# Performance work log

Measured on AMD Instinct MI355X. Metric: run time of the kernel, lower is better.

Reference implementation:

```python
import jax
import jax.numpy as jnp
from jax import lax

D_MODEL = 1024
BATCH = 1
SEQ = 16384
DEPTH = 4
DEC_BATCH = 32
DEC_SEQ = 64

CHUNK = 64
N_MIXERS = 3
N_LAYERS_A = (DEPTH + 2) // 3
N_LAYERS_B = (DEPTH + 1) // 3
N_LAYERS_C = DEPTH // 3
RMS_EPS = 1e-6
D_FF = (8 * D_MODEL + 3 * 256 - 1) // (3 * 256) * 256

A_HEAD = 64
A_HEADS = D_MODEL // A_HEAD
A_DECAY_LORA = 64
A_AAA_LORA = 64
A_GATE_LORA = 128
A_LNX_EPS = 64e-5

B_HEADS = 4
B_DK = D_MODEL // (2 * B_HEADS)
B_DV = D_MODEL // B_HEADS
B_GATE_LORA = 16
B_GATE_TAU = 16.0

C_HEADS = 8
C_DK = D_MODEL // C_HEADS
C_DV = D_MODEL // C_HEADS
C_CONV = 4
C_QKV = C_HEADS * (2 * C_DK + C_DV)


def rms_norm(x, g):
    xf = x.astype(jnp.float32)
    y = xf * lax.rsqrt(jnp.mean(xf * xf, axis=-1, keepdims=True) + RMS_EPS)
    return (y * g.astype(jnp.float32)).astype(x.dtype)


def gated_head_norm(o, gain, gate):
    on = o * lax.rsqrt(jnp.mean(o * o, axis=-1, keepdims=True) + RMS_EPS) * gain
    return on.reshape(gate.shape) * jax.nn.silu(gate)


def swiglu_ffn(x, w_in, w_out):
    gate, up = jnp.split(x @ w_in, 2, axis=-1)
    return (jax.nn.silu(gate) * up) @ w_out


def rwkv7_mix(x, shift_prev, wkv_prev, mu, w0, w1, w2, a0, a1, a2, g1, g2,
              k_k, k_a, r_k, w_rkv, w_o, lnx_w, lnx_b):
    B, T, D = x.shape
    H, N = A_HEADS, A_HEAD
    xf = x.astype(jnp.float32)
    x_prev = jnp.concatenate([shift_prev.astype(jnp.float32)[:, None, :], xf[:, :-1]], axis=1)
    xx = x_prev - xf
    xr, xw, xk, xv, xa, xg = (xf + xx * mu[i] for i in range(6))
    r = xr @ w_rkv[0]
    k = xk @ w_rkv[1]
    v = xv @ w_rkv[2]
    log_rate = -jax.nn.softplus(-(w0 + jnp.tanh(xw @ w1) @ w2)) - 0.5
    decay = jnp.exp(-jnp.exp(log_rate))
    a = jax.nn.sigmoid(a0 + (xa @ a1) @ a2)
    g = jax.nn.sigmoid(xg @ g1) @ g2
    heads = lambda t: t.reshape(B, T, H, N)
    kk = heads(k * k_k)
    kk = kk * lax.rsqrt(jnp.maximum(jnp.sum(kk * kk, axis=-1, keepdims=True), 1e-24))
    k_mod = heads(k * (1.0 + (a - 1.0) * k_a))
    r_h, v_h, w_h, a_h = heads(r), heads(v), heads(decay), heads(a)

    def step(S, inp):
        r_t, w_t, k_t, v_t, kk_t, a_t = inp
        S = (S * w_t[:, :, None, :]
             - jnp.einsum("bhvk,bhk->bhv", S, kk_t)[..., None] * (kk_t * a_t)[:, :, None, :]
             + v_t[..., None] * k_t[:, :, None, :])
        return S, jnp.einsum("bhvk,bhk->bhv", S, r_t)

    xs = tuple(jnp.moveaxis(t, 1, 0) for t in (r_h, w_h, k_mod, v_h, kk, a_h))
    S_fin, o = lax.scan(step, wkv_prev.astype(jnp.float32), xs)
    o = jnp.moveaxis(o, 0, 1)
    mean = jnp.mean(o, axis=-1, keepdims=True)
    var = jnp.mean(jnp.square(o - mean), axis=-1, keepdims=True)
    o = ((o - mean) * lax.rsqrt(var + A_LNX_EPS)).reshape(B, T, D) * lnx_w + lnx_b
    bonus = (jnp.sum(r_h * k_mod * r_k, axis=-1, keepdims=True) * v_h).reshape(B, T, D)
    y = ((o + bonus) * g) @ w_o
    return y.astype(x.dtype), x[:, -1], S_fin.astype(x.dtype)


def _blocks(t, C):
    B, T, H = t.shape[:3]
    return jnp.moveaxis(t.reshape(B, T // C, C, H, *t.shape[3:]), 3, 2)


def gla_chunked(q, k, v, gk, S0, C):
    B, T, H, DV = v.shape
    q, k, v, gk = (_blocks(t, C) for t in (q, k, v, gk))
    b = jnp.cumsum(gk, axis=-2)
    b_last = b[..., -1:, :]
    q_t = q * jnp.exp(b)
    k_t = k * jnp.exp(-b)
    k_hat = k * jnp.exp(b_last - b)
    incl = jnp.tril(jnp.ones((C, C), dtype=bool))
    A = jnp.where(incl, jnp.einsum("bnhik,bnhjk->bnhij", q_t, k_t), 0.0)
    o_intra = jnp.einsum("bnhij,bnhjv->bnhiv", A, v)
    kv_chunk = jnp.einsum("bnhjk,bnhjv->bnhkv", k_hat, v)
    chunk_decay = jnp.exp(b_last[..., 0, :])

    def step(S, inp):
        q_c, d_c, kv_c = inp
        return S * d_c[..., None] + kv_c, jnp.einsum("bhik,bhkv->bhiv", q_c, S)

    xs = tuple(jnp.moveaxis(t, 1, 0) for t in (q_t, chunk_decay, kv_chunk))
    S_fin, o_inter = lax.scan(step, S0, xs)
    o = o_intra + jnp.moveaxis(o_inter, 0, 1)
    return jnp.moveaxis(o, 2, 3).reshape(B, T, H, DV), S_fin


def gla_mix(x, kv_prev, w_in, w_a1, w_a2, b_a, onorm, w_o):
    B, T, _ = x.shape
    H, DK, DV = B_HEADS, B_DK, B_DV
    xf = x.astype(jnp.float32)
    q, k, v, gate = jnp.split(xf @ w_in, [H * DK, 2 * H * DK, 2 * H * DK + H * DV], axis=-1)
    gk = jax.nn.log_sigmoid((xf @ w_a1) @ w_a2 + b_a) / B_GATE_TAU
    o, S = gla_chunked(q.reshape(B, T, H, DK) * DK ** -0.5, k.reshape(B, T, H, DK),
                       v.reshape(B, T, H, DV), gk.reshape(B, T, H, DK),
                       kv_prev.astype(jnp.float32), min(CHUNK, T))
    y = gated_head_norm(o, onorm, gate) @ w_o
    return y.astype(x.dtype), S.astype(x.dtype)


def gdn_chunked(q, k, v, g, beta, S0, C):
    B, T, H, DV = v.shape
    q, k, v, g, beta = (_blocks(t, C) for t in (q, k, v, g, beta))
    gc = jnp.cumsum(g, axis=-1)
    incl = jnp.tril(jnp.ones((C, C), dtype=bool))
    strict = jnp.tril(jnp.ones((C, C), dtype=bool), -1)
    decay = jnp.where(incl, jnp.exp(jnp.where(incl, gc[..., :, None] - gc[..., None, :], 0.0)), 0.0)
    k_beta = k * beta[..., None]
    L = jnp.where(strict, jnp.einsum("bnhik,bnhjk->bnhij", k_beta, k) * decay, 0.0)
    rhs = jnp.concatenate([v * beta[..., None], k_beta * jnp.exp(gc)[..., None]], axis=-1)
    sol = lax.linalg.triangular_solve(jnp.eye(C, dtype=L.dtype) + L, rhs,
                                      left_side=True, lower=True, unit_diagonal=True)
    u, w = sol[..., :DV], sol[..., DV:]
    attn_qk = jnp.einsum("bnhik,bnhjk->bnhij", q, k) * decay
    q_dec = q * jnp.exp(gc)[..., None]
    k_dec = k * jnp.exp(gc[..., -1:] - gc)[..., None]
    chunk_decay = jnp.exp(gc[..., -1])

    def step(S, inp):
        q_c, k_c, u_c, w_c, a_c, d_c = inp
        v_new = u_c - jnp.einsum("bhik,bhkv->bhiv", w_c, S)
        o_c = jnp.einsum("bhik,bhkv->bhiv", q_c, S) + jnp.einsum("bhij,bhjv->bhiv", a_c, v_new)
        S = S * d_c[..., None, None] + jnp.einsum("bhjk,bhjv->bhkv", k_c, v_new)
        return S, o_c

    xs = tuple(jnp.moveaxis(t, 1, 0) for t in (q_dec, k_dec, u, w, attn_qk, chunk_decay))
    S_fin, o = lax.scan(step, S0, xs)
    o = jnp.moveaxis(o, 0, 1)
    return jnp.moveaxis(o, 2, 3).reshape(B, T, H, DV), S_fin


def gdn_mix(x, conv_prev, kv_prev, w_in, conv_w, a_log, dt_bias, onorm, w_o):
    B, T, _ = x.shape
    H, DK, DV = C_HEADS, C_DK, C_DV
    xf = x.astype(jnp.float32)
    qkv, z, b_raw, a_raw = jnp.split(xf @ w_in, [C_QKV, C_QKV + H * DV, C_QKV + H * DV + H], axis=-1)
    padded = jnp.concatenate([conv_prev.astype(jnp.float32), qkv], axis=1)
    conv = padded[:, 0:T] * conv_w[0]
    for i in range(1, C_CONV):
        conv = conv + padded[:, i:i + T] * conv_w[i]
    q, k, v = jnp.split(jax.nn.silu(conv), [H * DK, 2 * H * DK], axis=-1)
    l2 = lambda t: t * lax.rsqrt(jnp.sum(t * t, axis=-1, keepdims=True) + 1e-6)
    q = l2(q.reshape(B, T, H, DK)) * DK ** -0.5
    k = l2(k.reshape(B, T, H, DK))
    v = v.reshape(B, T, H, DV)
    beta = jax.nn.sigmoid(b_raw)
    g = -jnp.exp(a_log) * jax.nn.softplus(a_raw + dt_bias)
    o, S = gdn_chunked(q, k, v, g, beta, kv_prev.astype(jnp.float32), min(CHUNK, T))
    y = gated_head_norm(o, onorm, z) @ w_o
    return y.astype(x.dtype), padded[:, -(C_CONV - 1):].astype(x.dtype), S.astype(x.dtype)


def trunk(x, a_shift, a_wkv, b_kv, c_conv, c_kv, norm_mix, norm_ffn, norm_final,
          ffn_w_in, ffn_w_out, pa, pb, pc):
    out_a_shift, out_a_wkv, out_b_kv, out_c_conv, out_c_kv = [], [], [], [], []
    for i in range(DEPTH):
        j = i // N_MIXERS
        h = rms_norm(x, norm_mix[i])
        if i % N_MIXERS == 0:
            y, s_shift, s_wkv = rwkv7_mix(h, a_shift[j], a_wkv[j], *(p[j] for p in pa))
            out_a_shift.append(s_shift)
            out_a_wkv.append(s_wkv)
        elif i % N_MIXERS == 1:
            y, s_kv = gla_mix(h, b_kv[j], *(p[j] for p in pb))
            out_b_kv.append(s_kv)
        else:
            y, s_conv, s_kv = gdn_mix(h, c_conv[j], c_kv[j], *(p[j] for p in pc))
            out_c_conv.append(s_conv)
            out_c_kv.append(s_kv)
        x = x + y
        x = x + swiglu_ffn(rms_norm(x, norm_ffn[i]), ffn_w_in[i], ffn_w_out[i])
    return (rms_norm(x, norm_final), jnp.stack(out_a_shift), jnp.stack(out_a_wkv),
            jnp.stack(out_b_kv), jnp.stack(out_c_conv), jnp.stack(out_c_kv))


def setup_inputs(seed: int = 0) -> dict:
    key = jax.random.key(seed)
    keys = iter(jax.random.split(key, 64))

    def nrm(shape, scale):
        return jax.random.normal(next(keys), shape, jnp.float32) * scale

    def unif(shape, lo, hi):
        return jax.random.uniform(next(keys), shape, jnp.float32, lo, hi)

    D, F = D_MODEL, D_FF
    NA, NB, NCL = N_LAYERS_A, N_LAYERS_B, N_LAYERS_C
    return {
        "x_prompt": nrm((BATCH, SEQ, D), 1.0),
        "x_sample": nrm((DEC_BATCH, DEC_SEQ, D), 1.0),
        "state_a_shift": nrm((NA, DEC_BATCH, D), 1.0),
        "state_a_wkv": nrm((NA, DEC_BATCH, A_HEADS, A_HEAD, A_HEAD), 0.5),
        "state_b_kv": nrm((NB, DEC_BATCH, B_HEADS, B_DK, B_DV), 1.0),
        "state_c_conv": nrm((NCL, DEC_BATCH, C_CONV - 1, C_QKV), 1.0),
        "state_c_kv": nrm((NCL, DEC_BATCH, C_HEADS, C_DK, C_DV), 0.1),
        "norm_mix": 1.0 + nrm((DEPTH, D), 0.02),
        "norm_ffn": 1.0 + nrm((DEPTH, D), 0.02),
        "norm_final": 1.0 + nrm((D,), 0.02),
        "ffn_w_in": nrm((DEPTH, D, 2 * F), D ** -0.5),
        "ffn_w_out": nrm((DEPTH, F, D), F ** -0.5),
        "a_mu": unif((NA, 6, D), 0.0, 1.0),
        "a_w0": unif((NA, D), -6.0, -1.0),
# ... rest of the reference not shown
```

## Files before the change

### kernel.hip

```cpp
#include <hip/hip_runtime.h>
#include <hip/hip_cooperative_groups.h>
#include <cstdio>
#include <cstdint>
namespace cg = cooperative_groups;

typedef unsigned short bf16;
typedef __attribute__((ext_vector_type(8))) short bf16x8;
typedef __attribute__((ext_vector_type(4))) short bf16x4;
typedef __attribute__((ext_vector_type(4))) float f32x4;
typedef __attribute__((ext_vector_type(4))) unsigned u32x4;
typedef __attribute__((ext_vector_type(2))) unsigned u32x2;

#define DEVI __device__ __forceinline__

constexpr int Dm = 1024, FF = 2816, MT = 18432, MPR = 16384, NSS = 32, NCHUNK = 288, NPCH = 256;
constexpr size_t SLOT = (size_t)MT * 1024 * 2;
constexpr size_t WS_L1 = 8 * SLOT;
constexpr size_t WS_SM = WS_L1 + (size_t)MT * 256 * 2;
constexpr size_t WS_GAM = WS_SM + (size_t)MT * 16 * 4;
constexpr size_t WS_W = WS_GAM + (size_t)NCHUNK * 1024 * 4;
constexpr size_t W_FIN = 0, W_FOUT = 5767168, W_MIX = 8650752;
constexpr size_t WS_SINK = WS_W + (size_t)14200000 * 2 - 64;
constexpr size_t WS_BAR = WS_W + (size_t)14200000 * 2;
constexpr size_t WS_TOTAL = WS_BAR + 16384;
// ... 168 lines not shown
    if (n < 64) { v = *(const float4*)(w1 + kk * 64 + n); m = mu[1 * 1024 + kk]; }
    else if (n < 128) { v = *(const float4*)(a1 + kk * 64 + n - 64); m = mu[4 * 1024 + kk]; }
    else { v = *(const float4*)(g1 + kk * 128 + n - 128); m = mu[5 * 1024 + kk]; }
    float s = (k < 1024) ? (1.f - m) : m;
    return make_float4(v.x * s, v.y * s, v.z * s, v.w * s); } };
struct CvGlaIn { const float *win, *wa1;
  DEVI float4 operator()(int k, int n) const {
    if (n < 3072) return *(const float4*)(win + (size_t)k * 3072 + n);
    if (n < 3088) return *(const float4*)(wa1 + k * 16 + n - 3072);
    return make_float4(0, 0, 0, 0); } };

template <int TYPE>
DEVI void phase_norm(const P& p, int layer, int j, bool from_input, bool copy_x) {
  const int lane = threadIdx.x & 63, wave = threadIdx.x >> 6;
  const float* g = PIN(7) + layer * 1024;
  float* xres = POUT;
  bf16 *h = slot(p, 0), *hs = slot(p, 1), *xr = slot(p, 2), *xk = slot(p, 3), *xv = slot(p, 4);
  const float* mu = PIN(12) + (size_t)j * 6 * 1024;
  for (int row = blockIdx.x * 4 + wave; row < MT; row += gridDim.x * 4) {
    auto src = [&](int r) -> const float* {
      if (from_input) return r < MPR ? PIN(0) + (size_t)r * 1024 : PIN(1) + (size_t)(r - MPR) * 1024;
      return xres + (size_t)r * 1024; };
    const float* xp = src(row);
    float4 xv4[4]; float ss = 0.f;
#pragma unroll
    for (int i = 0; i < 4; ++i) { xv4[i] = *(const float4*)(xp + i * 256 + lane * 4); ss += xv4[i].x * xv4[i].x + xv4[i].y * xv4[i].y + xv4[i].z * xv4[i].z + xv4[i].w * xv4[i].w; }
    ss = wsum(ss);
    const float rstd = rsqrtf(ss * (1.f / 1024.f) + 1e-6f);
    if (copy_x) {
#pragma unroll
      for (int i = 0; i < 4; ++i) *(float4*)(xres + (size_t)row * 1024 + i * 256 + lane * 4) = xv4[i];
    }
    float hv[16];
#pragma unroll
    for (int i = 0; i < 4; ++i) { float4 gg = *(const float4*)(g + i * 256 + lane * 4);
      hv[i * 4 + 0] = xv4[i].x * rstd * gg.x; hv[i * 4 + 1] = xv4[i].y * rstd * gg.y; hv[i * 4 + 2] = xv4[i].z * rstd * gg.z; hv[i * 4 + 3] = xv4[i].w * rstd * gg.w; }
#pragma unroll
    for (int i = 0; i < 4; ++i) *(uint2*)(h + (size_t)row * 1024 + i * 256 + lane * 4) = make_uint2(pack2(hv[i * 4], hv[i * 4 + 1]), pack2(hv[i * 4 + 2], hv[i * 4 + 3]));
    if constexpr (TYPE == 0) {
      const bool is_p = row < MPR; const int tt = is_p ? row : ((row - MPR) & 63); const int b = is_p ? 0 : ((row - MPR) >> 6);
      float hp[16];
      if (tt == 0) {
        if (is_p) {
#pragma unroll
          for (int i = 0; i < 16; ++i) hp[i] = 0.f;
        } else {
          const float* sp = PIN(2) + ((size_t)j * NSS + b) * 1024;
#pragma unroll
          for (int i = 0; i < 4; ++i) { float4 v = *(const float4*)(sp + i * 256 + lane * 4); hp[i * 4] = v.x; hp[i * 4 + 1] = v.y; hp[i * 4 + 2] = v.z; hp[i * 4 + 3] = v.w; }
        }
      } else {
        const float* pp = src(row - 1); float4 pv[4]; float s2 = 0.f;
#pragma unroll
        for (int i = 0; i < 4; ++i) { pv[i] = *(const float4*)(pp + i * 256 + lane * 4); s2 += pv[i].x * pv[i].x + pv[i].y * pv[i].y + pv[i].z * pv[i].z + pv[i].w * pv[i].w; }
        s2 = wsum(s2); const float r2 = rsqrtf(s2 * (1.f / 1024.f) + 1e-6f);
#pragma unroll
        for (int i = 0; i < 4; ++i) { float4 gg = *(const float4*)(g + i * 256 + lane * 4);
          hp[i * 4] = pv[i].x * r2 * gg.x; hp[i * 4 + 1] = pv[i].y * r2 * gg.y; hp[i * 4 + 2] = pv[i].z * r2 * gg.z; hp[i * 4 + 3] = pv[i].w * r2 * gg.w; }
      }
#pragma unroll
      for (int i = 0; i < 4; ++i) {
        const int col = i * 256 + lane * 4; const size_t o = (size_t)row * 1024 + col;
        float4 m0 = *(const float4*)(mu + 0 * 1024 + col), m2 = *(const float4*)(mu + 2 * 1024 + col), m3 = *(const float4*)(mu + 3 * 1024 + col);
        const float mm0[4] = {m0.x, m0.y, m0.z, m0.w}, mm2[4] = {m2.x, m2.y, m2.z, m2.w}, mm3[4] = {m3.x, m3.y, m3.z, m3.w};
        float a[4], bb[4], c[4];
#pragma unroll
        for (int e = 0; e < 4; ++e) { float hh = hv[i * 4 + e], xx = hp[i * 4 + e] - hh; a[e] = hh + xx * mm0[e]; bb[e] = hh + xx * mm2[e]; c[e] = hh + xx * mm3[e]; }
        *(uint2*)(hs + o) = make_uint2(pack2(hp[i * 4], hp[i * 4 + 1]), pack2(hp[i * 4 + 2], hp[i * 4 + 3]));
        *(uint2*)(xr + o) = make_uint2(pack2(a[0], a[1]), pack2(a[2], a[3]));
        *(uint2*)(xk + o) = make_uint2(pack2(bb[0], bb[1]), pack2(bb[2], bb[3]));
        *(uint2*)(xv + o) = make_uint2(pack2(c[0], c[1]), pack2(c[2], c[3]));
      }
      if (is_p ? (row == MPR - 1) : (tt == 63)) {
        float* o = POUT + (is_p ? O_ASH_P + (size_t)j * 1024 : O_ASH_S + ((size_t)j * NSS + b) * 1024);
#pragma unroll
        for (int i = 0; i < 4; ++i) *(float4*)(o + i * 256 + lane * 4) = make_float4(hv[i * 4], hv[i * 4 + 1], hv[i * 4 + 2], hv[i * 4 + 3]);
      }
    }
  }
}

DEVI void phase_rms(const float* x, const float* g, bf16* dst, float* fdst) {
  const int lane = threadIdx.x & 63, wave = threadIdx.x >> 6;
  for (int row = blockIdx.x * 4 + wave; row < MT; row += gridDim.x * 4) {
    const float* xp = x + (size_t)row * 1024; float4 v[4]; float ss = 0.f;
#pragma unroll
    for (int i = 0; i < 4; ++i) { v[i] = *(const float4*)(xp + i * 256 + lane * 4); ss += v[i].x * v[i].x + v[i].y * v[i].y + v[i].z * v[i].z + v[i].w * v[i].w; }
    ss = wsum(ss); const float r = rsqrtf(ss * (1.f / 1024.f) + 1e-6f);
#pragma unroll
    for (int i = 0; i < 4; ++i) { float4 gg = *(const float4*)(g + i * 256 + lane * 4);
      float a = v[i].x * r * gg.x, b = v[i].y * r * gg.y, c = v[i].z * r * gg.z, d = v[i].w * r * gg.w;
      if (dst) *(uint2*)(dst + (size_t)row * 1024 + i * 256 + lane * 4) = make_uint2(pack2(a, b), pack2(c, d));
      else *(float4*)(fdst + (size_t)row * 1024 + i * 256 + lane * 4) = make_float4(a, b, c, d); }
  }
}

DEVI void phase_gdn_conv(const P& p) {
  const bf16* qkv = slot(p, 1); const float* cw = PIN(35); const float* cst = PIN(5);
  const int tid = threadIdx.x, lane = tid & 63;
  for (int item = blockIdx.x; item < MT * 3; item += gridDim.x) {
    const int row = item / 3, sec = item % 3, ch = sec * 1024 + tid * 4;
    const bool is_p = row < MPR; const int tt = is_p ? row : ((row - MPR) & 63); const int b = is_p ? 0 : ((row - MPR) >> 6);
    float acc[4] = {0.f, 0.f, 0.f, 0.f};
#pragma unroll
    for (int i = 0; i < 4; ++i) {
      const int pt = tt + i;
      float4 w = *(const float4*)(cw + i * 3072 + ch); float x[4];
      if (pt >= 3) { uint2 u = *(const uint2*)(qkv + (size_t)(row + i - 3) * 3072 + ch);
        x[0] = bf2f(u.x & 0xffff); x[1] = bf2f(u.x >> 16); x[2] = bf2f(u.y & 0xffff); x[3] = bf2f(u.y >> 16); }
      else if (!is_p) { float4 s = *(const float4*)(cst + ((size_t)b * 3 + pt) * 3072 + ch); x[0] = s.x; x[1] = s.y; x[2] = s.z; x[3] = s.w; }
      else { x[0] = x[1] = x[2] = x[3] = 0.f; }
      acc[0] += x[0] * w.x; acc[1] += x[1] * w.y; acc[2] += x[2] * w.z; acc[3] += x[3] * w.w;
    }
#pragma unroll
    for (int e = 0; e < 4; ++e) acc[e] = silu(acc[e]);
    if (sec < 2) {
      float ss = acc[0] * acc[0] + acc[1] * acc[1] + acc[2] * acc[2] + acc[3] * acc[3];
#pragma unroll
      for (int o = 16; o > 0; o >>= 1) ss += __shfl_xor(ss, o);
      float r = rsqrtf(ss + 1e-6f) * (sec == 0 ? 0.08838834764831845f : 1.f);
#pragma unroll
      for (int e = 0; e < 4; ++e) acc[e] *= r;
    }
    (void)lane;
    *(uint2*)(slot(p, 5 + sec) + (size_t)row * 1024 + tid * 4) = make_uint2(pack2(acc[0], acc[1]), pack2(acc[2], acc[3]));
  }
}

DEVI void mm_strip(const bf16* At, const bf16* Bt, f32x4 (&acc)[4], int wave, int lane) {
  const int lr = lane & 15, quad = lane >> 4;
#pragma unroll
  for (int ks = 0; ks < 2; ++ks) {
    bf16x8 a = *(const bf16x8*)(At + (wave * 16 + lr) * 72 + ks * 32 + quad * 8);
#pragma unroll
    for (int nb = 0; nb < 4; ++nb) {
      bf16x8 b = *(const bf16x8*)(Bt + (nb * 16 + lr) * 72 + ks * 32 + quad * 8);
      acc[nb] = __builtin_amdgcn_mfma_f32_16x16x32_bf16(a, b, acc[nb], 0, 0, 0);
    }
  }
}
DEVI void zero4(f32x4 (&a)[4]) {
#pragma unroll
  for (int i = 0; i < 4; ++i) a[i] = (f32x4){0.f, 0.f, 0.f, 0.f};
}

template <int CW> DEVI size_t cont_off(int r, int s, int LD) { const int idx = r * 64 + s; return (size_t)(idx / CW) * LD + (idx % CW); }

template <int TYPE>
DEVI void phase_prep(const P& p, int j, char* smem) {
  constexpr int NH = TYPE == 0 ? 16 : (TYPE == 1 ? 4 : 8);
  constexpr int DK = TYPE == 0 ? 64 : 128;
  constexpr int DV = TYPE == 0 ? 64 : (TYPE == 1 ? 256 : 128);
  constexpr bool LOW = TYPE != 1;
  constexpr int KT = 256 / DK, TPT = 64 / KT, DKH = DK / 64, DVH = DV / 64;
  constexpr int LDQ = TYPE == 1 ? 512 : 1024;
  bf16* X0 = (bf16*)smem; bf16* X1 = X0 + 4608; bf16* Y0 = X1 + 4608; bf16* Y1 = Y0 + 4608;
  float* Lb = (float*)smem;
  bf16* LkT = (bf16*)(smem + 16384); bf16* Ak = LkT + 4608; bf16* nAb = Ak + 4608;
  bf16* M1 = (bf16*)smem;
  bf16* Tt = (bf16*)(smem + 44032); bf16* St1 = Tt + 4608; bf16* St2 = St1 + 4608;
  if (TYPE == 1) { Y0 = (bf16*)(smem + 9216); Ak = (bf16*)(smem + 18432); St1 = (bf16*)(smem + 27648); }
  float* lgL = (float*)(smem + 36864);
  float* tot = (float*)(smem + 71680);
  float* sc_beta = (float*)(smem + 73728);
  float* sc_eg = sc_beta + 64; float* sc_lg = sc_eg + 64; float* sc_g = sc_lg + 64;

  bf16 *Aq, *Akk, *Av, *Ald = nullptr, *Aa = nullptr, *Oq, *Okt, *Ovt, *Ow = nullptr, *Obt = nullptr, *Ool, *Ou0 = nullptr;
  if (TYPE == 0) { Aq = slot(p, 5); Akk = slot(p, 6); Av = slot(p, 7); Ald = slot(p, 2); Aa = slot(p, 3);
    Oq = Aq; Okt = Akk; Ovt = Av; Ow = Ald; Obt = Aa; Ool = slot(p, 0); Ou0 = slot(p, 1); }
  else if (TYPE == 1) { Aq = slot(p, 1); Akk = slot(p, 1) + (size_t)MT * 512; Av = slot(p, 2); Oq = Aq; Okt = Akk; Ovt = Av; Ool = slot(p, 4); }
  else { Aq = slot(p, 5); Akk = slot(p, 6); Av = slot(p, 7); Oq = Aq; Okt = Akk; Ovt = Av; Ow = slot(p, 1); Obt = slot(p, 2); Ool = slot(p, 3); Ou0 = slot(p, 0); }
  float* sm = (float*)(PWS + WS_SM);
  float* gam = (float*)(PWS + WS_GAM);

  for (int item = blockIdx.x; item < NCHUNK * NH; item += gridDim.x) {
    const int c = item / NH, h = item % NH;
    const size_t rb = (size_t)c * 64;
    int tid = threadIdx.x; asm volatile("" : "+v"(tid));
    const int lane = tid & 63, wave = tid >> 6, lr = lane & 15, quad = lane >> 4;
    const int k = tid % DK, tg = tid / DK;
    const int vv = tid & 63, tgv = tid >> 6;
    unsigned qP[TPT / 2], ktP[TPT / 2], kapP[(TYPE == 0) ? TPT / 2 : 1], bvP[(TYPE == 0) ? TPT / 2 : 1];
    float lg[(TYPE == 0) ? TPT : 1], ldv[(TYPE == 0) ? TPT : 1];
    unsigned vP[DVH][8];
    auto lo16 = [](unsigned w) { return __uint_as_float(w << 16); };
    auto hi16 = [](unsigned w) { return __uint_as_float(w & 0xffff0000u); };
#define GETP(arr, e) (((e) & 1) ? hi16(arr[(e) >> 1]) : lo16(arr[(e) >> 1]))
#pragma unroll
    for (int vh = 0; vh < DVH; ++vh)
#pragma unroll
      for (int e = 0; e < 8; ++e) {
        const bf16 a = Av[(rb + tgv * 16 + 2 * e) * 1024 + h * DV + vh * 64 + vv], b = Av[(rb + tgv * 16 + 2 * e + 1) * 1024 + h * DV + vh * 64 + vv];
        vP[vh][e] = (unsigned)a | ((unsigned)b << 16);
        asm volatile("" : "+v"(vP[vh][e]));
      }
    if constexpr (TYPE == 2) {
      if (tid < 64) {
        const float a_log = PIN(36)[h], dtb = PIN(37)[h];
        const float braw = sm[(rb + tid) * 16 + h], araw = sm[(rb + tid) * 16 + 8 + h];
        const float gt = -__expf(a_log) * softplus(araw + dtb);
        sc_beta[tid] = sigm(braw); sc_eg[tid] = __expf(gt); sc_g[tid] = gt;
        float cs = gt;
#pragma unroll
        for (int o = 1; o < 64; o <<= 1) { float n = __shfl_up(cs, o); if (lane >= o) cs += n; }
        sc_lg[tid] = cs;
      }
      __syncthreads();
    }
    if constexpr (TYPE == 0) {
      const float k_k = PIN(21)[j * 1024 + h * 64 + k], k_a = PIN(22)[j * 1024 + h * 64 + k], r_k = PIN(23)[j * 1024 + h * 64 + k];
      float run = 0.f;
#pragma unroll
      for (int e2 = 0; e2 < TPT / 2; ++e2) {
        float qq[2], ka[2], kq[2], bq[2];
#pragma unroll
        for (int u = 0; u < 2; ++u) {
          const int e = e2 * 2 + u;
          const size_t o = (rb + tg * TPT + e) * 1024 + h * 64 + k;
          const float r = bf2f(Aq[o]), kr = bf2f(Akk[o]), av = bf2f(Aa[o]), l = bf2f(Ald[o]);
          const float kk = kr * k_k;
          const float inv = rsqrtf(fmaxf(wsum(kk * kk), 1e-24f));
          qq[u] = r; ka[u] = kk * inv; kq[u] = kr * (1.f + (av - 1.f) * k_a); bq[u] = ka[u] * av; ldv[e] = l;
          const float bo = wsum(r * kq[u] * r_k);
          if (lane == 0) sm[(rb + tg * TPT + e) * 16 + h] = bo;
          run += l; lg[e] = run;
        }
        qP[e2] = pack2(qq[0], qq[1]); kapP[e2] = pack2(ka[0], ka[1]); ktP[e2] = pack2(kq[0], kq[1]); bvP[e2] = pack2(bq[0], bq[1]);
        asm volatile("" : "+v"(qP[e2]), "+v"(kapP[e2]), "+v"(ktP[e2]), "+v"(bvP[e2]));
      }
      tot[tg * 128 + k] = run;
    } else if constexpr (TYPE == 1) {
      float w2[16];
#pragma unroll
      for (int i = 0; i < 16; ++i) w2[i] = PIN(30)[i * 512 + h * 128 + k];
      const float ba = PIN(31)[h * 128 + k];
      float run = 0.f;
#pragma unroll
      for (int e = 0; e < TPT; ++e) {
        const size_t row = rb + tg * TPT + e;
        float s = ba;
#pragma unroll
        for (int i = 0; i < 16; ++i) s += sm[row * 16 + i] * w2[i];
        const float gk = (fminf(s, 0.f) - log1pf(__expf(-fabsf(s)))) * (1.f / 16.f);
        run += gk; lgL[(tg * TPT + e) * 128 + k] = run;
        __builtin_amdgcn_sched_barrier(0);
      }
#pragma unroll
      for (int e2 = 0; e2 < TPT / 2; ++e2) {
        const size_t row = rb + tg * TPT + 2 * e2;
        qP[e2] = (unsigned)Aq[row * 512 + h * 128 + k] | ((unsigned)Aq[(row + 1) * 512 + h * 128 + k] << 16);
        ktP[e2] = (unsigned)Akk[row * 512 + h * 128 + k] | ((unsigned)Akk[(row + 1) * 512 + h * 128 + k] << 16);
        asm volatile("" : "+v"(qP[e2]), "+v"(ktP[e2]));
      }
      tot[tg * 128 + k] = run;
    } else {
#pragma unroll
      for (int e2 = 0; e2 < TPT / 2; ++e2) {
        const size_t o = (rb + tg * TPT + 2 * e2) * 1024 + h * 128 + k;
        qP[e2] = (unsigned)Aq[o] | ((unsigned)Aq[o + 1024] << 16);
        ktP[e2] = (unsigned)Akk[o] | ((unsigned)Akk[o + 1024] << 16);
        asm volatile("" : "+v"(qP[e2]), "+v"(ktP[e2]));
      }
    }
    __syncthreads();
    float lgC;
    if constexpr (TYPE == 2) { lgC = sc_lg[63]; }
    else {
      float off = 0.f, all = 0.f;
#pragma unroll
      for (int g2 = 0; g2 < KT; ++g2) { const float tv = tot[g2 * 128 + k]; all += tv; if (g2 < tg) off += tv; }
      if constexpr (TYPE == 0) {
#pragma unroll
        for (int e = 0; e < TPT; ++e) lg[e] += off;
      } else {
#pragma unroll
        for (int e = 0; e < TPT; ++e) lgL[(tg * TPT + e) * 128 + k] += off;
      }
      lgC = all;
    }
#define QV(e) GETP(qP, e)
#define LGV(e, t) ((TYPE == 2) ? sc_lg[t] : ((TYPE == 1) ? lgL[(t) * 128 + k] : lg[(TYPE == 0) ? (e) : 0]))
#define LPREV(e, t) ((TYPE == 0) ? (lg[(TYPE == 0) ? (e) : 0] - ldv[(TYPE == 0) ? (e) : 0]) : (sc_lg[t] - sc_g[t]))
#define KTV(e, t) ((TYPE == 2) ? (sc_beta[t] * GETP(ktP, e)) : GETP(ktP, e))
#define KAPV(e, t) ((TYPE == 2) ? GETP(ktP, e) : GETP(kapP, (TYPE == 0) ? (e) : 0))
#define BVV(e, t) ((TYPE == 2) ? (sc_beta[t] * sc_eg[t] * GETP(ktP, e)) : GETP(bvP, (TYPE == 0) ? (e) : 0))
    f32x4 sacc[LOW ? 4 : 1][4];
#pragma unroll
    for (int a = 0; a < (LOW ? 4 : 1); ++a) zero4(sacc[a]);
#pragma unroll
    for (int kh = 0; kh < DKH; ++kh) {
      if (k / 64 == kh) {
        const int kk = k & 63;
#pragma unroll
        for (int e = 0; e < TPT; ++e) {
          const int t = tg * TPT + e;
          if constexpr (TYPE == 2) {
            X0[t * 72 + kk] = f2bf(QV(e)); Y0[t * 72 + kk] = f2bf(KTV(e, t));
            X1[t * 72 + kk] = f2bf(KAPV(e, t)); Y1[t * 72 + kk] = f2bf(BVV(e, t));
          } else {
            const float lgt = LGV(e, t);
            const float el = __expf(lgt), eml = __expf(-lgt);
            X0[t * 72 + kk] = f2bf(QV(e) * el);
            Y0[t * 72 + kk] = f2bf(KTV(e, t) * eml);
            if constexpr (LOW) {
              X1[t * 72 + kk] = f2bf(KAPV(e, t) * __expf(LPREV(e, t)));
              Y1[t * 72 + kk] = f2bf(BVV(e, t) * eml);
            }
          }
          __builtin_amdgcn_sched_barrier(0);
        }
      }
      __syncthreads();
      mm_strip(X0, Y0, sacc[0], wave, lane);
      if constexpr (LOW) { mm_strip(X0, Y1, sacc[1], wave, lane); mm_strip(X1, Y0, sacc[2], wave, lane); mm_strip(X1, Y1, sacc[3], wave, lane); }
      __syncthreads();
    }
#pragma unroll
    for (int nb = 0; nb < 4; ++nb)
#pragma unroll
      for (int jj = 0; jj < 4; ++jj) {
        const int t = wave * 16 + quad * 4 + jj, s = nb * 16 + lr;
        float da = 1.f, dl = 1.f;
        if constexpr (TYPE == 2) { const float dd = sc_lg[t] - sc_lg[s]; da = __expf(fminf(dd, 0.f)); dl = __expf(fminf(dd - sc_g[t], 0.f)); }
        Ak[t * 72 + s] = f2bf(s <= t ? sacc[0][nb][jj] * da : 0.f);
        if constexpr (LOW) {
          nAb[t * 72 + s] = f2bf(s <= t ? -sacc[1][nb][jj] * da : 0.f);
          LkT[s * 72 + t] = f2bf(s < t ? sacc[2][nb][jj] * dl : 0.f);
          Lb[t * 64 + (s & 3) * 16 + (s >> 2)] = s < t ? sacc[3][nb][jj] * dl : 0.f;
        }
      }
    __syncthreads();
    f32x4 acc[4];
    if constexpr (LOW) {
      {
        const int q = lane & 3, jc = wave * 16 + (lane >> 2);
        float xr[16];
#pragma unroll
        for (int i = 0; i < 16; ++i) xr[i] = 0.f;
#pragma unroll
        for (int t = 0; t < 64; ++t) {
          float s = 0.f;
          const float* Lr = Lb + t * 64 + q * 16;
#pragma unroll
          for (int i = 0; i < (t + 3) / 4; ++i) s += Lr[i] * xr[i];
          s += __shfl_xor(s, 1); s += __shfl_xor(s, 2);
          s = ((t == jc) ? 1.f : 0.f) - s;
          xr[t >> 2] = (q == (t & 3)) ? s : xr[t >> 2];
          if (q == 0) Tt[t * 72 + jc] = f2bf(s);
          __builtin_amdgcn_sched_barrier(0);
        }
      }
      __syncthreads();
      zero4(acc); mm_strip(Tt, LkT, acc, wave, lane);
#pragma unroll
      for (int nb = 0; nb < 4; ++nb)
#pragma unroll
        for (int jj = 0; jj < 4; ++jj) M1[(wave * 16 + quad * 4 + jj) * 72 + nb * 16 + lr] = f2bf(acc[nb][jj]);
      __syncthreads();
    }
#pragma unroll
    for (int vh = 0; vh < DVH; ++vh) {
#pragma unroll
      for (int e = 0; e < 8; ++e) *(unsigned*)(St1 + vv * 72 + tgv * 16 + 2 * e) = vP[vh][e];
      __syncthreads();
      if constexpr (LOW) {
        zero4(acc); mm_strip(M1, St1, acc, wave, lane);
#pragma unroll
        for (int nb = 0; nb < 4; ++nb)
#pragma unroll
          for (int jj = 0; jj < 4; ++jj) {
            const int t = wave * 16 + quad * 4 + jj, col = nb * 16 + lr; const bf16 u = f2bf(acc[nb][jj]);
            St2[col * 72 + t] = u;
          }
#pragma unroll
        for (int nb = 0; nb < 4; ++nb)
          *(uint2*)(Ou0 + (((((size_t)c * NH + h) * (DV / 16) + vh * 4 + nb) * 4 + wave) * 64 + lane) * 4) = make_uint2(pack2(acc[nb][0], acc[nb][1]), pack2(acc[nb][2], acc[nb][3]));
        __syncthreads();
      }
      zero4(acc); mm_strip(Ak, St1, acc, wave, lane);
      if constexpr (LOW) mm_strip(nAb, St2, acc, wave, lane);
#pragma unroll
      for (int nb = 0; nb < 4; ++nb)
        *(uint2*)(Ool + (((((size_t)c * NH + h) * (DV / 16) + vh * 4 + nb) * 4 + wave) * 64 + lane) * 4) = make_uint2(pack2(acc[nb][0], acc[nb][1]), pack2(acc[nb][2], acc[nb][3]));
      __syncthreads();
    }
    if constexpr (LOW) {
#pragma unroll
      for (int kh = 0; kh < DKH; ++kh) {
        if (k / 64 == kh) {
          const int kk = k & 63;
#pragma unroll
          for (int e = 0; e < TPT; ++e) {
            const int t = tg * TPT + e;
            St1[kk * 72 + t] = f2bf(KAPV(e, t) * __expf(LPREV(e, t)));
            LkT[t * 72 + kk] = f2bf(QV(e) * __expf(LGV(e, t)));
            __builtin_amdgcn_sched_barrier(0);
          }
        }
        __syncthreads();
        zero4(acc); mm_strip(Tt, St1, acc, wave, lane);
#pragma unroll
        for (int nb = 0; nb < 4; ++nb)
#pragma unroll
          for (int jj = 0; jj < 4; ++jj) {
            const int t = wave * 16 + quad * 4 + jj, col = nb * 16 + lr; const bf16 u = f2bf(acc[nb][jj]);
            St2[col * 72 + t] = u;
            Ow[(rb + t) * 1024 + h * DK + kh * 64 + col] = u;
          }
        __syncthreads();
        zero4(acc); mm_strip(nAb, St2, acc, wave, lane);
#pragma unroll
        for (int nb = 0; nb < 4; ++nb)
#pragma unroll
          for (int jj = 0; jj < 4; ++jj) {
            const int t = wave * 16 + quad * 4 + jj, col = nb * 16 + lr;
            Oq[(rb + t) * LDQ + h * DK + kh * 64 + col] = f2bf(acc[nb][jj] + bf2f(LkT[t * 72 + col]));
          }
        __syncthreads();
      }
    } else {
#pragma unroll
      for (int e = 0; e < TPT; ++e) { Oq[(rb + tg * TPT + e) * LDQ + h * DK + k] = f2bf(QV(e) * __expf(LGV(e, tg * TPT + e))); __builtin_amdgcn_sched_barrier(0); }
    }
    {
      unsigned wk[TPT / 2], wb[LOW ? TPT / 2 : 1];
#pragma unroll
      for (int e = 0; e < TPT; e += 2) {
        const int t0 = tg * TPT + e;
        const float d0 = __expf(lgC - LGV(e, t0)), d1 = __expf(lgC - LGV(e + 1, t0 + 1));
        wk[e / 2] = pack2(KTV(e, t0) * d0, KTV(e + 1, t0 + 1) * d1);
        if constexpr (LOW) wb[e / 2] = pack2(BVV(e, t0) * d0, BVV(e + 1, t0 + 1) * d1);
        __builtin_amdgcn_sched_barrier(0);
      }
      const size_t co = rb * LDQ + h * DK + cont_off<DK>(k, tg * TPT, LDQ);
#pragma unroll
      for (int e = 0; e < TPT / 8; ++e) {
        *(uint4*)(Okt + co + e * 8) = make_uint4(wk[e * 4], wk[e * 4 + 1], wk[e * 4 + 2], wk[e * 4 + 3]);
        if constexpr (LOW) *(uint4*)(Obt + co + e * 8) = make_uint4(wb[e * 4], wb[e * 4 + 1], wb[e * 4 + 2], wb[e * 4 + 3]);
      }
#pragma unroll
      for (int vh = 0; vh < DVH; ++vh) {
        const unsigned* wv = vP[vh];
        const size_t vo = rb * 1024 + h * DV + cont_off<DV>(vh * 64 + vv, tgv * 16, 1024);
        *(uint4*)(Ovt + vo) = make_uint4(wv[0], wv[1], wv[2], wv[3]);
        *(uint4*)(Ovt + vo + 8) = make_uint4(wv[4], wv[5], wv[6], wv[7]);
      }
      if (tg == 0) gam[((size_t)c * NH + h) * DK + k] = __expf(lgC);
    }
    __syncthreads();
  }
}

template <int TYPE>
DEVI void phase_seq(const P& p, int j) {
  constexpr int NH = TYPE == 0 ? 16 : (TYPE == 1 ? 4 : 8);
  constexpr int DK = TYPE == 0 ? 64 : 128;
  constexpr int DV = TYPE == 0 ? 64 : (TYPE == 1 ? 256 : 128);
  constexpr bool LOW = TYPE != 1;
  constexpr int NVB = DV / 16, MB = DK / 16, KS = DK / 32;
  constexpr int LDQ = TYPE == 1 ? 512 : 1024;
  constexpr int IPS = NH * NVB;
  const int lane = threadIdx.x & 63, wave = threadIdx.x >> 6, lr = lane & 15, quad = lane >> 4;
  const bf16 *Qp, *Kt, *Vt, *Wp = nullptr, *Bt = nullptr, *U0 = nullptr; bf16* Ol;
  if (TYPE == 0) { Qp = slot(p, 5); Kt = slot(p, 6); Vt = slot(p, 7); Wp = slot(p, 2); Bt = slot(p, 3); Ol = slot(p, 0); U0 = slot(p, 1); }
  else if (TYPE == 1) { Qp = slot(p, 1); Kt = slot(p, 1) + (size_t)MT * 512; Vt = slot(p, 2); Ol = slot(p, 4); }
  else { Qp = slot(p, 5); Kt = slot(p, 6); Vt = slot(p, 7); Wp = slot(p, 1); Bt = slot(p, 2); Ol = slot(p, 3); U0 = slot(p, 0); }
  const float* gam = (const float*)(PWS + WS_GAM);
  const int nitems = 33 * IPS;
  for (int item = wave * gridDim.x + blockIdx.x; item < nitems; item += gridDim.x * 4) {
    const int seq = item / IPS, rem = item % IPS, h = rem / NVB, vb = rem % NVB;
    const int c0 = seq == 0 ? 0 : NPCH + seq - 1, nc = seq == 0 ? NPCH : 1;
    const int vcol = vb * 16 + lr;
    f32x4 H[MB];
    if (seq == 0) {
#pragma unroll
      for (int m = 0; m < MB; ++m) H[m] = (f32x4){0.f, 0.f, 0.f, 0.f};
    } else {
      const int b = seq - 1;
      if (TYPE == 0) {
        const float* S = PIN(3) + (((size_t)j * NSS + b) * 16 + h) * 4096 + (size_t)vcol * 64;
#pragma unroll
        for (int m = 0; m < MB; ++m) { float4 v = *(const float4*)(S + m * 16 + quad * 4); H[m] = (f32x4){v.x, v.y, v.z, v.w}; }
      } else {
        const float* S = PIN(TYPE == 1 ? 4 : 6) + ((size_t)b * NH + h) * DK * DV + vcol;
#pragma unroll
        for (int m = 0; m < MB; ++m)
#pragma unroll
          for (int jj = 0; jj < 4; ++jj) H[m][jj] = S[(size_t)(m * 16 + quad * 4 + jj) * DV];
      }
    }
    unsigned tsink = 0;
    for (int c = c0; c < c0 + nc; ++c) {
      const size_t rb = (size_t)c * 64;
      int ln = threadIdx.x & 63; asm volatile("" : "+v"(ln));
      const int lr = ln & 15, quad = ln >> 4, vcol = vb * 16 + lr;
      const bf16* qb = Qp + rb * LDQ + h * DK;
      const bf16* wb = LOW ? Wp + rb * 1024 + h * DK : nullptr;
      const bf16* kb = Kt + rb * LDQ + h * DK;
      const bf16* bb = LOW ? Bt + rb * 1024 + h * DK : nullptr;
      const bf16* vtb = Vt + rb * 1024 + h * DV;
      const size_t fo = ((((size_t)c * NH + h) * NVB + vb) * 4) * 256 + ln * 4;
      const float* gp = gam + ((size_t)c * NH + h) * DK + quad * 4;
      bf16x8 hb[KS];
#pragma unroll
      for (int ks = 0; ks < KS; ++ks) {
        const u32x4 hw = {pack2(H[2 * ks][0], H[2 * ks][1]), pack2(H[2 * ks][2], H[2 * ks][3]), pack2(H[2 * ks + 1][0], H[2 * ks + 1][1]), pack2(H[2 * ks + 1][2], H[2 * ks + 1][3])};
        hb[ks] = __builtin_bit_cast(bf16x8, hw);
      }
      uint2 oin[4], uin[4]; bf16x8 qa[4][KS], wa[LOW ? 4 : 1][KS];
      bf16x8 vbop[2], kfr[MB][2], bfr[LOW ? MB : 1][2]; float4 gv[MB];
#define LOAD_A(tb) do { oin[tb] = *(const uint2*)(Ol + fo + (tb) * 256); if constexpr (LOW) uin[tb] = *(const uint2*)(U0 + fo + (tb) * 256); \
        _Pragma("unroll") for (int ks = 0; ks < KS; ++ks) { const int off_ = ((tb) * 16 + lr) * LDQ + ks * 32 + quad * 4; \
          bf16x4 lo_ = *(const bf16x4*)(qb + off_), hi_ = *(const bf16x4*)(qb + off_ + 16); qa[tb][ks] = __builtin_shufflevector(lo_, hi_, 0, 1, 2, 3, 4, 5, 6, 7); \
          if constexpr (LOW) { const int ow_ = ((tb) * 16 + lr) * 1024 + ks * 32 + quad * 4; bf16x4 wl_ = *(const bf16x4*)(wb + ow_), wh_ = *(const bf16x4*)(wb + ow_ + 16); \
            wa[tb][ks] = __builtin_shufflevector(wl_, wh_, 0, 1, 2, 3, 4, 5, 6, 7); } } } while (0)
// ... 505 lines not shown
```

Before: 9.737 ms.

## Batch loads and reuse rows in rms, conv and chunk-prep phases

RMS norm now has each wave process two rows at once so more loads are in flight. The causal conv handles 8 rows per item from 11 loaded rows, so each input row is reused by overlapping windows instead of being reloaded four times. The chunk-prep code issues all per-thread global loads up front into register arrays, splits a serial dot-product accumulation into two chains, and drops several sched_barrier hints so the compiler can interleave memory and math. The cost is higher register pressure, which could lower occupancy.

```diff
diff --git a/kernel.hip b/kernel.hip
--- a/kernel.hip
+++ b/kernel.hip
@@ -274,48 +274,68 @@
 
 DEVI void phase_rms(const float* x, const float* g, bf16* dst, float* fdst) {
   const int lane = threadIdx.x & 63, wave = threadIdx.x >> 6;
-  for (int row = blockIdx.x * 4 + wave; row < MT; row += gridDim.x * 4) {
-    const float* xp = x + (size_t)row * 1024; float4 v[4]; float ss = 0.f;
-#pragma unroll
-    for (int i = 0; i < 4; ++i) { v[i] = *(const float4*)(xp + i * 256 + lane * 4); ss += v[i].x * v[i].x + v[i].y * v[i].y + v[i].z * v[i].z + v[i].w * v[i].w; }
-    ss = wsum(ss); const float r = rsqrtf(ss * (1.f / 1024.f) + 1e-6f);
+  const int nw = gridDim.x * 4;
+  for (int row = blockIdx.x * 4 + wave; row < MT; row += 2 * nw) {
+    const int row2 = row + nw; const bool has2 = row2 < MT;
+    float4 v[4], v2[4]; float ss = 0.f, ss2 = 0.f;
+#pragma unroll
+    for (int i = 0; i < 4; ++i) v[i] = *(const float4*)(x + (size_t)row * 1024 + i * 256 + lane * 4);
+    if (has2) {
+#pragma unroll
+      for (int i = 0; i < 4; ++i) v2[i] = *(const float4*)(x + (size_t)row2 * 1024 + i * 256 + lane * 4);
+    } else {
+#pragma unroll
+      for (int i = 0; i < 4; ++i) v2[i] = make_float4(0.f, 0.f, 0.f, 0.f);
+    }
+#pragma unroll
+    for (int i = 0; i < 4; ++i) { ss += v[i].x * v[i].x + v[i].y * v[i].y + v[i].z * v[i].z + v[i].w * v[i].w; ss2 += v2[i].x * v2[i].x + v2[i].y * v2[i].y + v2[i].z * v2[i].z + v2[i].w * v2[i].w; }
+    ss = wsum(ss); ss2 = wsum(ss2);
+    const float r = rsqrtf(ss * (1.f / 1024.f) + 1e-6f), r2 = rsqrtf(ss2 * (1.f / 1024.f) + 1e-6f);
 #pragma unroll
     for (int i = 0; i < 4; ++i) { float4 gg = *(const float4*)(g + i * 256 + lane * 4);
-      float a = v[i].x * r * gg.x, b = v[i].y * r * gg.y, c = v[i].z * r * gg.z, d = v[i].w * r * gg.w;
-      if (dst) *(uint2*)(dst + (size_t)row * 1024 + i * 256 + lane * 4) = make_uint2(pack2(a, b), pack2(c, d));
-      else *(float4*)(fdst + (size_t)row * 1024 + i * 256 + lane * 4) = make_float4(a, b, c, d); }
+      { float a = v[i].x * r * gg.x, b = v[i].y * r * gg.y, c = v[i].z * r * gg.z, d = v[i].w * r * gg.w;
+        if (dst) *(uint2*)(dst + (size_t)row * 1024 + i * 256 + lane * 4) = make_uint2(pack2(a, b), pack2(c, d));
+        else *(float4*)(fdst + (size_t)row * 1024 + i * 256 + lane * 4) = make_float4(a, b, c, d); }
+      if (has2) { float a = v2[i].x * r2 * gg.x, b = v2[i].y * r2 * gg.y, c = v2[i].z * r2 * gg.z, d = v2[i].w * r2 * gg.w;
+        if (dst) *(uint2*)(dst + (size_t)row2 * 1024 + i * 256 + lane * 4) = make_uint2(pack2(a, b), pack2(c, d));
+        else *(float4*)(fdst + (size_t)row2 * 1024 + i * 256 + lane * 4) = make_float4(a, b, c, d); }
+    }
   }
 }
 
 DEVI void phase_gdn_conv(const P& p) {
   const bf16* qkv = slot(p, 1); const float* cw = PIN(35); const float* cst = PIN(5);
-  const int tid = threadIdx.x, lane = tid & 63;
-  for (int item = blockIdx.x; item < MT * 3; item += gridDim.x) {
-    const int row = item / 3, sec = item % 3, ch = sec * 1024 + tid * 4;
-    const bool is_p = row < MPR; const int tt = is_p ? row : ((row - MPR) & 63); const int b = is_p ? 0 : ((row - MPR) >> 6);
-    float acc[4] = {0.f, 0.f, 0.f, 0.f};
-#pragma unroll
-    for (int i = 0; i < 4; ++i) {
-      const int pt = tt + i;
-      float4 w = *(const float4*)(cw + i * 3072 + ch); float x[4];
-      if (pt >= 3) { uint2 u = *(const uint2*)(qkv + (size_t)(row + i - 3) * 3072 + ch);
-        x[0] = bf2f(u.x & 0xffff); x[1] = bf2f(u.x >> 16); x[2] = bf2f(u.y & 0xffff); x[3] = bf2f(u.y >> 16); }
-      else if (!is_p) { float4 s = *(const float4*)(cst + ((size_t)b * 3 + pt) * 3072 + ch); x[0] = s.x; x[1] = s.y; x[2] = s.z; x[3] = s.w; }
-      else { x[0] = x[1] = x[2] = x[3] = 0.f; }
-      acc[0] += x[0] * w.x; acc[1] += x[1] * w.y; acc[2] += x[2] * w.z; acc[3] += x[3] * w.w;
-    }
-#pragma unroll
-    for (int e = 0; e < 4; ++e) acc[e] = silu(acc[e]);
-    if (sec < 2) {
-      float ss = acc[0] * acc[0] + acc[1] * acc[1] + acc[2] * acc[2] + acc[3] * acc[3];
-#pragma unroll
-      for (int o = 16; o > 0; o >>= 1) ss += __shfl_xor(ss, o);
-      float r = rsqrtf(ss + 1e-6f) * (sec == 0 ? 0.08838834764831845f : 1.f);
-#pragma unroll
-      for (int e = 0; e < 4; ++e) acc[e] *= r;
-    }
-    (void)lane;
-    *(uint2*)(slot(p, 5 + sec) + (size_t)row * 1024 + tid * 4) = make_uint2(pack2(acc[0], acc[1]), pack2(acc[2], acc[3]));
+  const int tid = threadIdx.x;
+  for (int item = blockIdx.x; item < (MT / 8) * 3; item += gridDim.x) {
+    const int row0 = (item / 3) * 8, sec = item % 3, ch = sec * 1024 + tid * 4;
+    const bool is_p = row0 < MPR; const int tt0 = is_p ? row0 : ((row0 - MPR) & 63); const int b = is_p ? 0 : ((row0 - MPR) >> 6);
+    float x[11][4];
+#pragma unroll
+    for (int i = 0; i < 11; ++i) {
+      const int pt = tt0 + i;
+      if (pt >= 3) { uint2 u = *(const uint2*)(qkv + (size_t)(row0 + i - 3) * 3072 + ch);
+        x[i][0] = bf2f(u.x & 0xffff); x[i][1] = bf2f(u.x >> 16); x[i][2] = bf2f(u.y & 0xffff); x[i][3] = bf2f(u.y >> 16); }
+      else if (!is_p) { float4 s = *(const float4*)(cst + ((size_t)b * 3 + pt) * 3072 + ch); x[i][0] = s.x; x[i][1] = s.y; x[i][2] = s.z; x[i][3] = s.w; }
+      else { x[i][0] = x[i][1] = x[i][2] = x[i][3] = 0.f; }
+    }
+    float w[4][4];
+#pragma unroll
+    for (int i = 0; i < 4; ++i) { float4 ww = *(const float4*)(cw + i * 3072 + ch); w[i][0] = ww.x; w[i][1] = ww.y; w[i][2] = ww.z; w[i][3] = ww.w; }
+#pragma unroll
+    for (int o = 0; o < 8; ++o) {
+      float acc[4];
+#pragma unroll
+      for (int e = 0; e < 4; ++e) { acc[e] = x[o][e] * w[0][e] + x[o + 1][e] * w[1][e] + x[o + 2][e] * w[2][e] + x[o + 3][e] * w[3][e]; acc[e] = silu(acc[e]); }
+      if (sec < 2) {
+        float ss = acc[0] * acc[0] + acc[1] * acc[1] + acc[2] * acc[2] + acc[3] * acc[3];
+#pragma unroll
+        for (int sft = 16; sft > 0; sft >>= 1) ss += __shfl_xor(ss, sft);
+        const float r = rsqrtf(ss + 1e-6f) * (sec == 0 ? 0.08838834764831845f : 1.f);
+#pragma unroll
+        for (int e = 0; e < 4; ++e) acc[e] *= r;
+      }
+      *(uint2*)(slot(p, 5 + sec) + (size_t)(row0 + o) * 1024 + tid * 4) = make_uint2(pack2(acc[0], acc[1]), pack2(acc[2], acc[3]));
+    }
   }
 }
 
@@ -379,13 +399,13 @@
     auto hi16 = [](unsigned w) { return __uint_as_float(w & 0xffff0000u); };
 #define GETP(arr, e) (((e) & 1) ? hi16(arr[(e) >> 1]) : lo16(arr[(e) >> 1]))
 #pragma unroll
-    for (int vh = 0; vh < DVH; ++vh)
-#pragma unroll
-      for (int e = 0; e < 8; ++e) {
-        const bf16 a = Av[(rb + tgv * 16 + 2 * e) * 1024 + h * DV + vh * 64 + vv], b = Av[(rb + tgv * 16 + 2 * e + 1) * 1024 + h * DV + vh * 64 + vv];
-        vP[vh][e] = (unsigned)a | ((unsigned)b << 16);
-        asm volatile("" : "+v"(vP[vh][e]));
-      }
+    for (int vh = 0; vh < DVH; ++vh) {
+      bf16 va[16];
+#pragma unroll
+      for (int e = 0; e < 16; ++e) va[e] = Av[(rb + tgv * 16 + e) * 1024 + h * DV + vh * 64 + vv];
+#pragma unroll
+      for (int e = 0; e < 8; ++e) { vP[vh][e] = (unsigned)va[2 * e] | ((unsigned)va[2 * e + 1] << 16); asm volatile("" : "+v"(vP[vh][e])); }
+    }
     if constexpr (TYPE == 2) {
       if (tid < 64) {
         const float a_log = PIN(36)[h], dtb = PIN(37)[h];
@@ -402,14 +422,19 @@
     if constexpr (TYPE == 0) {
       const float k_k = PIN(21)[j * 1024 + h * 64 + k], k_a = PIN(22)[j * 1024 + h * 64 + k], r_k = PIN(23)[j * 1024 + h * 64 + k];
       float run = 0.f;
+      bf16 rr[TPT], rk[TPT], ra[TPT], rl[TPT];
+#pragma unroll
+      for (int e = 0; e < TPT; ++e) {
+        const size_t o = (rb + tg * TPT + e) * 1024 + h * 64 + k;
+        rr[e] = Aq[o]; rk[e] = Akk[o]; ra[e] = Aa[o]; rl[e] = Ald[o];
+      }
 #pragma unroll
       for (int e2 = 0; e2 < TPT / 2; ++e2) {
         float qq[2], ka[2], kq[2], bq[2];
 #pragma unroll
         for (int u = 0; u < 2; ++u) {
           const int e = e2 * 2 + u;
-          const size_t o = (rb + tg * TPT + e) * 1024 + h * 64 + k;
-          const float r = bf2f(Aq[o]), kr = bf2f(Akk[o]), av = bf2f(Aa[o]), l = bf2f(Ald[o]);
+          const float r = bf2f(rr[e]), kr = bf2f(rk[e]), av = bf2f(ra[e]), l = bf2f(rl[e]);
           const float kk = kr * k_k;
           const float inv = rsqrtf(fmaxf(wsum(kk * kk), 1e-24f));
           qq[u] = r; ka[u] = kk * inv; kq[u] = kr * (1.f + (av - 1.f) * k_a); bq[u] = ka[u] * av; ldv[e] = l;
@@ -426,31 +451,43 @@
 #pragma unroll
       for (int i = 0; i < 16; ++i) w2[i] = PIN(30)[i * 512 + h * 128 + k];
       const float ba = PIN(31)[h * 128 + k];
+      float* a1s = (float*)(smem + 69632);
+      (void)a1s;
+      bf16 rq[TPT], rk[TPT];
+#pragma unroll
+      for (int e = 0; e < TPT; ++e) { const size_t row = rb + tg * TPT + e; rq[e] = Aq[row * 512 + h * 128 + k]; rk[e] = Akk[row * 512 + h * 128 + k]; }
+      float4 ar[TPT][4];
       float run = 0.f;
 #pragma unroll
-      for (int e = 0; e < TPT; ++e) {
-        const size_t row = rb + tg * TPT + e;
-        float s = ba;
-#pragma unroll
-        for (int i = 0; i < 16; ++i) s += sm[row * 16 + i] * w2[i];
-        const float gk = (fminf(s, 0.f) - log1pf(__expf(-fabsf(s)))) * (1.f / 16.f);
-        run += gk; lgL[(tg * TPT + e) * 128 + k] = run;
-        __builtin_amdgcn_sched_barrier(0);
+      for (int e = 0; e < TPT; e += 4) {
+#pragma unroll
+        for (int u = 0; u < 4; ++u)
+#pragma unroll
+          for (int q4 = 0; q4 < 4; ++q4) ar[e + u][q4] = *(const float4*)(sm + (rb + tg * TPT + e + u) * 16 + q4 * 4);
+#pragma unroll
+        for (int u = 0; u < 4; ++u) {
+          float s = ba;
+#pragma unroll
+          for (int q4 = 0; q4 < 4; ++q4) { const float4 a4 = ar[e + u][q4]; s += a4.x * w2[q4 * 4] + a4.y * w2[q4 * 4 + 1] + a4.z * w2[q4 * 4 + 2] + a4.w * w2[q4 * 4 + 3]; }
+          const float gk = (fminf(s, 0.f) - log1pf(__expf(-fabsf(s)))) * (1.f / 16.f);
+          run += gk; lgL[(tg * TPT + e + u) * 128 + k] = run;
+        }
       }
 #pragma unroll
       for (int e2 = 0; e2 < TPT / 2; ++e2) {
-        const size_t row = rb + tg * TPT + 2 * e2;
-        qP[e2] = (unsigned)Aq[row * 512 + h * 128 + k] | ((unsigned)Aq[(row + 1) * 512 + h * 128 + k] << 16);
-        ktP[e2] = (unsigned)Akk[row * 512 + h * 128 + k] | ((unsigned)Akk[(row + 1) * 512 + h * 128 + k] << 16);
+        qP[e2] = (unsigned)rq[2 * e2] | ((unsigned)rq[2 * e2 + 1] << 16);
+        ktP[e2] = (unsigned)rk[2 * e2] | ((unsigned)rk[2 * e2 + 1] << 16);
         asm volatile("" : "+v"(qP[e2]), "+v"(ktP[e2]));
       }
       tot[tg * 128 + k] = run;
     } else {
+      bf16 rq[TPT], rk[TPT];
+#pragma unroll
+      for (int e = 0; e < TPT; ++e) { const size_t o = (rb + tg * TPT + e) * 1024 + h * 128 + k; rq[e] = Aq[o]; rk[e] = Akk[o]; }
 #pragma unroll
       for (int e2 = 0; e2 < TPT / 2; ++e2) {
-        const size_t o = (rb + tg * TPT + 2 * e2) * 1024 + h * 128 + k;
-        qP[e2] = (unsigned)Aq[o] | ((unsigned)Aq[o + 1024] << 16);
-        ktP[e2] = (unsigned)Akk[o] | ((unsigned)Akk[o + 1024] << 16);
+        qP[e2] = (unsigned)rq[2 * e2] | ((unsigned)rq[2 * e2 + 1] << 16);
+        ktP[e2] = (unsigned)rk[2 * e2] | ((unsigned)rk[2 * e2 + 1] << 16);
         asm volatile("" : "+v"(qP[e2]), "+v"(ktP[e2]));
       }
     }
@@ -499,7 +536,6 @@
               Y1[t * 72 + kk] = f2bf(BVV(e, t) * eml);
             }
           }
-          __builtin_amdgcn_sched_barrier(0);
         }
       }
       __syncthreads();
@@ -531,15 +567,15 @@
         for (int i = 0; i < 16; ++i) xr[i] = 0.f;
 #pragma unroll
         for (int t = 0; t < 64; ++t) {
-          float s = 0.f;
+          float s = 0.f, s2 = 0.f;
           const float* Lr = Lb + t * 64 + q * 16;
 #pragma unroll
-          for (int i = 0; i < (t + 3) / 4; ++i) s += Lr[i] * xr[i];
+          for (int i = 0; i < (t + 3) / 4; ++i) { if (i & 1) s2 += Lr[i] * xr[i]; else s += Lr[i] * xr[i]; }
+          s += s2;
           s += __shfl_xor(s, 1); s += __shfl_xor(s, 2);
           s = ((t == jc) ? 1.f : 0.f) - s;
           xr[t >> 2] = (q == (t & 3)) ? s : xr[t >> 2];
           if (q == 0) Tt[t * 72 + jc] = f2bf(s);
-          __builtin_amdgcn_sched_barrier(0);
         }
       }
       __syncthreads();
@@ -586,8 +622,7 @@
             const int t = tg * TPT + e;
             St1[kk * 72 + t] = f2bf(KAPV(e, t) * __expf(LPREV(e, t)));
             LkT[t * 72 + kk] = f2bf(QV(e) * __expf(LGV(e, t)));
-            __builtin_amdgcn_sched_barrier(0);
-          }
+            }
         }
         __syncthreads();
         zero4(acc); mm_strip(Tt, St1, acc, wave, lane);
@@ -612,7 +647,7 @@
       }
     } else {
 #pragma unroll
-      for (int e = 0; e < TPT; ++e) { Oq[(rb + tg * TPT + e) * LDQ + h * DK + k] = f2bf(QV(e) * __expf(LGV(e, tg * TPT + e))); __builtin_amdgcn_sched_barrier(0); }
+      for (int e = 0; e < TPT; ++e) { Oq[(rb + tg * TPT + e) * LDQ + h * DK + k] = f2bf(QV(e) * __expf(LGV(e, tg * TPT + e))); }
     }
     {
       unsigned wk[TPT / 2], wb[LOW ? TPT / 2 : 1];
@@ -622,7 +657,6 @@
         const float d0 = __expf(lgC - LGV(e, t0)), d1 = __expf(lgC - LGV(e + 1, t0 + 1));
         wk[e / 2] = pack2(KTV(e, t0) * d0, KTV(e + 1, t0 + 1) * d1);
         if constexpr (LOW) wb[e / 2] = pack2(BVV(e, t0) * d0, BVV(e + 1, t0 + 1) * d1);
-        __builtin_amdgcn_sched_barrier(0);
       }
       const size_t co = rb * LDQ + h * DK + cont_off<DK>(k, tg * TPT, LDQ);
 #pragma unroll
```

New measurement: 8.917 ms. 1.09x faster.
